# Kernel optimization log

Hardware: AMD Instinct MI355X
Metric: run time of the kernel (lower is better)

Reference implementation:

```python
"""Two-layer interleaved hybrid decoder trunk.

Layer 0: pre-RMSNorm -> stick-breaking attention (strictly causal, no positional
         encoding) -> residual; pre-RMSNorm -> causal depthwise-conv gated MLP -> residual.
Layer 1: pre-RMSNorm -> DSA-style sparse attention (lightning indexer, top-k key
         gather, QK-norm + rotary, causal) -> residual; pre-RMSNorm -> conv gated MLP -> residual.

Input  x: (BATCH, SEQ, D_MODEL) float32
Output  : (BATCH, SEQ, D_MODEL)
"""
import math
import jax, jax.numpy as jnp
from jax import lax

D_MODEL = 2048
BATCH = 4
SEQ = 2048
DEPTH = 2

N_MIXERS = 2
N_HEADS = 16
HEAD_DIM = D_MODEL // N_HEADS
DSA_KV_HEADS = 4
DSA_GROUP = N_HEADS // DSA_KV_HEADS
IDX_HEADS = 16
IDX_DIM = 128
TOPK_MAX = 256
Q_BLOCK = 128
D_FF = 5632
CONV_WIDTH = 3
ROPE_THETA = 10000.0
NORM_EPS = 1e-6
N_A_LAYERS = (DEPTH + 1) // 2
N_B_LAYERS = DEPTH // 2

DSA_Q_COLS = N_HEADS * HEAD_DIM
DSA_KV_COLS = DSA_KV_HEADS * HEAD_DIM
DSA_QI_COLS = IDX_HEADS * IDX_DIM
DSA_KI_COLS = IDX_DIM
DSA_WI_COLS = IDX_HEADS
DSA_IN_COLS = DSA_Q_COLS + 2 * DSA_KV_COLS + DSA_QI_COLS + DSA_KI_COLS + DSA_WI_COLS


def _rmsnorm(x, g):
    xf = x.astype(jnp.float32)
    y = xf * lax.rsqrt(jnp.mean(xf * xf, axis=-1, keepdims=True) + NORM_EPS)
    return (y * g.astype(jnp.float32)).astype(x.dtype)


def _rope_tables(seq_len, dim):
    inv_freq = 1.0 / (ROPE_THETA ** (jnp.arange(0, dim, 2, dtype=jnp.float32) / dim))
    ang = jnp.arange(seq_len, dtype=jnp.float32)[:, None] * inv_freq[None, :]
    return jnp.cos(ang), jnp.sin(ang)


def _rope(x, cos, sin):
    half = x.shape[-1] // 2
    shp = (x.shape[1],) + (1,) * (x.ndim - 3) + (half,)
    c = cos.reshape(shp).astype(x.dtype)
    s = sin.reshape(shp).astype(x.dtype)
    x1, x2 = x[..., :half], x[..., half:]
    return jnp.concatenate([x1 * c - x2 * s, x2 * c + x1 * s], axis=-1)


def _stick_breaking_attention(h, w_qkv, w_o):
    B, S, _ = h.shape
    qkv = (h @ w_qkv).reshape(B, S, 3, N_HEADS, HEAD_DIM)
    q = qkv[:, :, 0].transpose(0, 2, 1, 3)
    k = qkv[:, :, 1].transpose(0, 2, 1, 3)
    v = qkv[:, :, 2].transpose(0, 2, 1, 3)
    nb = S // Q_BLOCK
    q_blocks = q.reshape(B, N_HEADS, nb, Q_BLOCK, HEAD_DIM).transpose(2, 0, 1, 3, 4)
    s_pos = jnp.arange(S)
    scale = 1.0 / math.sqrt(HEAD_DIM)

    def one_block(args):
        qb, bi = args
        t_pos = bi * Q_BLOCK + jnp.arange(Q_BLOCK)
        z = jnp.einsum('bhtd,bhsd->bhts', qb, k).astype(jnp.float32) * scale
        mask = (s_pos[None, :] < t_pos[:, None])[None, None]
        neg_log_1m_beta = jnp.where(mask, jax.nn.softplus(z), 0.0)
        between = lax.cumsum(neg_log_1m_beta, axis=3, reverse=True) - neg_log_1m_beta
        log_a = jax.nn.log_sigmoid(z) - between
        a = jnp.where(mask, jnp.exp(log_a), 0.0)
        return jnp.einsum('bhts,bhsd->bhtd', a.astype(v.dtype), v)

    out = lax.map(one_block, (q_blocks, jnp.arange(nb)))
    out = out.transpose(1, 0, 3, 2, 4).reshape(B, S, N_HEADS * HEAD_DIM)
    return out @ w_o


def _dsa_attention(h, w_in, q_norm_g, k_norm_g, ik_norm_g, w_o):
    B, S, _ = h.shape
    proj = h @ w_in
    o0 = DSA_Q_COLS
    o1 = o0 + DSA_KV_COLS
    o2 = o1 + DSA_KV_COLS
    o3 = o2 + DSA_QI_COLS
    o4 = o3 + DSA_KI_COLS
    q = proj[..., :o0].reshape(B, S, N_HEADS, HEAD_DIM)
    k = proj[..., o0:o1].reshape(B, S, DSA_KV_HEADS, HEAD_DIM)
    v = proj[..., o1:o2].reshape(B, S, DSA_KV_HEADS, HEAD_DIM)
    qi = proj[..., o2:o3].reshape(B, S, IDX_HEADS, IDX_DIM)
    ki = proj[..., o3:o4]
    wi = proj[..., o4:]

    cos, sin = _rope_tables(S, HEAD_DIM)
    q = _rope(_rmsnorm(q, q_norm_g), cos, sin)
    k = _rope(_rmsnorm(k, k_norm_g), cos, sin)
    cos_i, sin_i = _rope_tables(S, IDX_DIM)
    qi = _rope(qi, cos_i, sin_i)
    ki = _rope(_rmsnorm(ki, ik_norm_g), cos_i, sin_i)

    topk = min(TOPK_MAX, S // 4)
    nb = S // Q_BLOCK
    q_b = q.reshape(B, nb, Q_BLOCK, N_HEADS, HEAD_DIM).swapaxes(0, 1)
    qi_b = qi.reshape(B, nb, Q_BLOCK, IDX_HEADS, IDX_DIM).swapaxes(0, 1)
    wi_b = wi.reshape(B, nb, Q_BLOCK, IDX_HEADS).swapaxes(0, 1)
    s_pos = jnp.arange(S)
    b_idx = jnp.arange(B)[:, None, None]
    idx_scale = 1.0 / math.sqrt(IDX_DIM)
    head_w_scale = 1.0 / math.sqrt(IDX_HEADS)
    attn_scale = 1.0 / math.sqrt(HEAD_DIM)

    def one_block(args):
        qb, qib, wib, bi = args
        t_pos = bi * Q_BLOCK + jnp.arange(Q_BLOCK)
        logits = jnp.einsum('bthe,bse->bths', qib, ki).astype(jnp.float32) * idx_scale
        score = jnp.einsum('bths,bth->bts', jax.nn.relu(logits),
                           wib.astype(jnp.float32)) * head_w_scale
        admissible = (s_pos[None, :] <= t_pos[:, None])[None]
        score = jnp.where(admissible, score, -jnp.inf)
        _, sel = lax.top_k(score, topk)
        k_sel = k[b_idx, sel]
        v_sel = v[b_idx, sel]
        valid = sel <= t_pos[None, :, None]
        qg = qb.reshape(B, Q_BLOCK, DSA_KV_HEADS, DSA_GROUP, HEAD_DIM)
        s = jnp.einsum('btgrd,btkgd->btgrk', qg, k_sel).astype(jnp.float32) * attn_scale
        s = jnp.where(valid[:, :, None, None, :], s, -jnp.inf)
        p = jax.nn.softmax(s, axis=-1)
        o = jnp.einsum('btgrk,btkgd->btgrd', p.astype(v.dtype), v_sel)
        return o.reshape(B, Q_BLOCK, N_HEADS * HEAD_DIM)

    out = lax.map(one_block, (q_b, qi_b, wi_b, jnp.arange(nb)))
    out = out.swapaxes(0, 1).reshape(B, S, N_HEADS * HEAD_DIM)
    return out @ w_o


def _conv_ffn(h, w_up, conv_w, conv_b, w_down):
    u = h @ w_up
    S = u.shape[1]
    up = jnp.pad(u, ((0, 0), (CONV_WIDTH - 1, 0), (0, 0)))
    c = conv_b
    for j in range(CONV_WIDTH):
        c = c + up[:, j:j + S] * conv_w[j]
    gate, val = jnp.split(c, 2, axis=-1)
    return (jax.nn.silu(gate) * val) @ w_down


def setup_inputs(seed: int = 0) -> dict:
    key = jax.random.key(seed)
    ks = jax.random.split(key, 16)
    f32 = jnp.float32

    def nrm(k, shape, fan_in):
        return jax.random.normal(k, shape, f32) * (fan_in ** -0.5)

    def gain(k, shape):
        return 1.0 + 0.02 * jax.random.normal(k, shape, f32)

    return {
        "x": jax.random.normal(ks[0], (BATCH, SEQ, D_MODEL), f32),
        "attn_norm_g": gain(ks[1], (DEPTH, D_MODEL)),
        "ffn_norm_g": gain(ks[2], (DEPTH, D_MODEL)),
        "sb_w_qkv": nrm(ks[3], (N_A_LAYERS, D_MODEL, 3 * N_HEADS * HEAD_DIM), D_MODEL),
        "sb_w_o": nrm(ks[4], (N_A_LAYERS, N_HEADS * HEAD_DIM, D_MODEL), N_HEADS * HEAD_DIM),
        "dsa_w_in": nrm(ks[5], (N_B_LAYERS, D_MODEL, DSA_IN_COLS), D_MODEL),
        "dsa_q_norm_g": gain(ks[6], (N_B_LAYERS, HEAD_DIM)),
        "dsa_k_norm_g": gain(ks[7], (N_B_LAYERS, HEAD_DIM)),
        "dsa_ik_norm_g": gain(ks[8], (N_B_LAYERS, IDX_DIM)),
        "dsa_w_o": nrm(ks[9], (N_B_LAYERS, N_HEADS * HEAD_DIM, D_MODEL), N_HEADS * HEAD_DIM),
        "ffn_w_up": nrm(ks[10], (DEPTH, D_MODEL, 2 * D_FF), D_MODEL),
        "ffn_conv_w": nrm(ks[11], (DEPTH, CONV_WIDTH, 2 * D_FF), CONV_WIDTH),
        "ffn_conv_b": 0.01 * jax.random.normal(ks[12], (DEPTH, 2 * D_FF), f32),
        "ffn_w_down": nrm(ks[13], (DEPTH, D_FF, D_MODEL), D_FF),
    }


def reference(x, attn_norm_g, ffn_norm_g, sb_w_qkv, sb_w_o, dsa_w_in, dsa_q_norm_g,
              dsa_k_norm_g, dsa_ik_norm_g, dsa_w_o, ffn_w_up, ffn_conv_w, ffn_conv_b,
              ffn_w_down):
    for i in range(DEPTH):
        h = _rmsnorm(x, attn_norm_g[i])
        j = i // N_MIXERS
        if i % N_MIXERS == 0:
            mix = _stick_breaking_attention(h, sb_w_qkv[j], sb_w_o[j])
        else:
            mix = _dsa_attention(h, dsa_w_in[j], dsa_q_norm_g[j], dsa_k_norm_g[j],
                                 dsa_ik_norm_g[j], dsa_w_o[j])
        x = x + mix
        h = _rmsnorm(x, ffn_norm_g[i])
        x = x + _conv_ffn(h, ffn_w_up[i], ffn_conv_w[i], ffn_conv_b[i], ffn_w_down[i])
    return x
```

## Files before the change

kernel.hip:

```cpp
#include <hip/hip_runtime.h>
#include <hip/hip_cooperative_groups.h>
#include <cstdio>
#include <cstdint>
namespace cg = cooperative_groups;

#ifndef MK_ONE_LAUNCH
#define MK_ONE_LAUNCH 1
#endif

#define LAS __attribute__((address_space(3)))
typedef unsigned short bf16_t;
typedef short bf16x8 __attribute__((ext_vector_type(8)));
typedef short s16x4 __attribute__((ext_vector_type(4)));
typedef float f32x4 __attribute__((ext_vector_type(4)));
typedef float f32x2 __attribute__((ext_vector_type(2)));
typedef float f32x16 __attribute__((ext_vector_type(16)));
typedef unsigned u32x4 __attribute__((ext_vector_type(4)));
typedef unsigned u32x2 __attribute__((ext_vector_type(2)));
typedef __bf16 bf16x2_t __attribute__((ext_vector_type(2)));

constexpr int BATCH = 4, SEQ = 2048, DM = 2048, NH = 16, HD = 128, MTOK = BATCH * SEQ;
constexpr int FF = 5632, NUP = 2 * FF, NQKV = 3 * DM;
constexpr int KVH = 4, NIN = 5264, NINP = 5376;
constexpr int TOPK = 256;
constexpr float NORM_EPS = 1e-6f;
constexpr float LOG2E = 1.4426950408889634f;
constexpr float QSCALE = 0.08838834764831845f * LOG2E;

constexpr size_t MiB = 1u << 20;
constexpr size_t WS_WQKV = 0, WS_WO0 = 24 * MiB, WS_WIN = 32 * MiB, WS_WO1 = 53 * MiB, WS_WUP = 61 * MiB  , WS_WDN = 149 * MiB  ;
constexpr size_t WS_GAIN = 197 * MiB + 512 * 1024  ;
constexpr size_t WS_ROPE = 193 * MiB  , WS_PART = 194 * MiB, WS_MASK = 195 * MiB, WS_WI = 197 * MiB, WS_KI = 198 * MiB;
constexpr size_t WS_XB = 200 * MiB, WS_X1 = 232 * MiB, WS_X2 = 296 * MiB;
constexpr size_t WS_SCR = 360 * MiB;
constexpr size_t WS_U = WS_SCR, WS_ACT = WS_SCR + 176 * MiB;
constexpr size_t WS_Q = WS_SCR, WS_K = WS_SCR + 32 * MiB, WS_VT = WS_SCR + 64 * MiB, WS_O = WS_SCR + 96 * MiB, WS_QI = WS_SCR + 128 * MiB, WS_KD = WS_SCR + 160 * MiB, WS_VTD = WS_SCR + 168 * MiB;
constexpr size_t WS_CTL = WS_ACT + 88 * MiB, CTL_BYTES = 65536;
constexpr size_t WS_END = WS_CTL + CTL_BYTES;

constexpr int LDS_EPI = 131072;
constexpr int LDS_MISC = LDS_EPI + 8192;
constexpr int LDS_BYTES = 147456;

__device__ __forceinline__ unsigned pk2(float lo, float hi) { f32x2 v = {lo, hi}; bf16x2_t b = __builtin_convertvector(v, bf16x2_t); return __builtin_bit_cast(unsigned, b); }
__device__ __forceinline__ bf16_t f2bf(float f) { return (bf16_t)(pk2(f, 0.f) & 0xffffu); }
__device__ __forceinline__ int crow(int r, int hi) { return (r & 3) + 8 * (r >> 2) + 4 * hi; }
__device__ __forceinline__ bf16x8 pack8(const f32x16& p, int b) {
    u32x4 w; w.x = pk2(p[b], p[b + 1]); w.y = pk2(p[b + 2], p[b + 3]); w.z = pk2(p[b + 4], p[b + 5]); w.w = pk2(p[b + 6], p[b + 7]);
    return __builtin_bit_cast(bf16x8, w);
}
__device__ __forceinline__ float swap_sum(float v) { auto rr = __builtin_amdgcn_permlane32_swap(__float_as_uint(v), __float_as_uint(v), false, false); return __uint_as_float(rr[0]) + __uint_as_float(rr[1]); }
__device__ __forceinline__ float swap_max(float v) { auto rr = __builtin_amdgcn_permlane32_swap(__float_as_uint(v), __float_as_uint(v), false, false); return fmaxf(__uint_as_float(rr[0]), __uint_as_float(rr[1])); }
__device__ __forceinline__ float wave_sum(float v) {
#pragma unroll
    for (int o = 1; o < 64; o <<= 1) v += __shfl_xor(v, o);
    return v;
}
__device__ __forceinline__ float row_rstd(const float* part, int row, int fq) {
// ... 407 lines not shown
    }
};

enum { WM_PLAIN = 0, WM_UP = 1, WM_IN = 2 };
__device__ __forceinline__ int colmap(int kind, int np) {
    if (kind == WM_UP) { const int pn = np >> 8, bj = (np >> 7) & 1, q = np & 127; return bj * FF + 128 * pn + q; }
    if (kind == WM_IN) { const int hh = np >> 7, p = np & 127, d = 16 * (p >> 5) + (p & 15) + 64 * ((p >> 4) & 1);
        if (hh < 41) return hh * 128 + d; return (p < 16) ? (5248 + p) : -1; }
    return np;
}
struct WJ { const float* W; const float* gain; bf16_t* WT; int K, N, NP, kind, local; };
__device__ __forceinline__ void tr_load(const WJ& j, int lane, f32x4 (&v)[16]) {
    const int nblk = j.NP / 64, kb = j.local / nblk, nb = j.local - kb * nblk, k0 = 64 * kb, n0 = 64 * nb;
    const int src = colmap(j.kind, n0 + 4 * (lane & 15)), rg = lane >> 4;
    const float* p = j.W + (size_t)(k0 + rg) * j.N + (src >= 0 ? src : 0);
#pragma unroll
    for (int i = 0; i < 16; ++i) { v[i] = *(const f32x4*)(p + (size_t)(4 * i) * j.N); if (src < 0) v[i] = (f32x4){0.f, 0.f, 0.f, 0.f}; }
}
__device__ __forceinline__ void tr_process(const WJ& j, int lane, const f32x4 (&v)[16], LAS float* scr) {
    const int nblk = j.NP / 64, kb = j.local / nblk, nb = j.local - kb * nblk, k0 = 64 * kb, n0 = 64 * nb;
    const int rg = lane >> 4, cg = lane & 15;
    float gl = 1.0f; if (j.gain) gl = j.gain[k0 + lane];
#pragma unroll
    for (int i = 0; i < 16; ++i) { const int kk = 4 * i + rg; const float g = __shfl(gl, kk); LAS float* d = scr + kk * 65 + 4 * cg;
        d[0] = v[i][0] * g; d[1] = v[i][1] * g; d[2] = v[i][2] * g; d[3] = v[i][3] * g; }
    asm volatile("s_waitcnt lgkmcnt(0)" ::: "memory");
    const int c = lane & 7;
#pragma unroll
    for (int jj = 0; jj < 8; ++jj) { const int n = (lane >> 3) + 8 * jj; const LAS float* s = scr + (8 * c) * 65 + n;
        u32x4 o; o.x = pk2(s[0 * 65], s[1 * 65]); o.y = pk2(s[2 * 65], s[3 * 65]); o.z = pk2(s[4 * 65], s[5 * 65]); o.w = pk2(s[6 * 65], s[7 * 65]);
        *(u32x4*)(j.WT + (size_t)(n0 + n) * j.K + k0 + 8 * c) = o; }
    asm volatile("s_waitcnt lgkmcnt(0)" ::: "memory");
}

struct Args {
    const float* x; const float* attn_g; const float* ffn_g; const float* w_qkv; const float* w_o0; const float* w_in;
    const float* qn_g; const float* kn_g; const float* ikn_g; const float* w_o1; const float* w_up; const float* conv_w; const float* conv_b; const float* w_down;
    float* out; unsigned char* ws; int ph_lo, ph_hi;
};

constexpr int WI0 = 32 * 96, WI1 = WI0 + 32 * 32, WI2 = WI1 + 32 * 84, WI3 = WI2 + 32 * 32, WI4 = WI3 + 32 * 176, WI5 = WI4 + 32 * 176, WI6 = WI5 + 88 * 32, WI7 = WI6 + 88 * 32;
__device__ __forceinline__ WJ wj_decode(const Args& a, int it) {
    unsigned char* ws = a.ws; WJ j;
    if (it < WI0)      j = WJ{a.w_qkv, nullptr, (bf16_t*)(ws + WS_WQKV), DM, NQKV, NQKV, WM_PLAIN, it};
    else if (it < WI1) j = WJ{a.w_o0, nullptr, (bf16_t*)(ws + WS_WO0), DM, DM, DM, WM_PLAIN, it - WI0};
    else if (it < WI2) j = WJ{a.w_in, a.attn_g + DM, (bf16_t*)(ws + WS_WIN), DM, NIN, NINP, WM_IN, it - WI1};
    else if (it < WI3) j = WJ{a.w_o1, nullptr, (bf16_t*)(ws + WS_WO1), DM, DM, DM, WM_PLAIN, it - WI2};
    else if (it < WI4) j = WJ{a.w_up, a.ffn_g, (bf16_t*)(ws + WS_WUP), DM, NUP, NUP, WM_UP, it - WI3};
    else if (it < WI5) j = WJ{a.w_up + (size_t)DM * NUP, a.ffn_g + DM, (bf16_t*)(ws + WS_WUP + 44 * MiB), DM, NUP, NUP, WM_UP, it - WI4};
    else if (it < WI6) j = WJ{a.w_down, nullptr, (bf16_t*)(ws + WS_WDN), FF, DM, DM, WM_PLAIN, it - WI5};
    else               j = WJ{a.w_down + (size_t)FF * DM, nullptr, (bf16_t*)(ws + WS_WDN + 22 * MiB), FF, DM, DM, WM_PLAIN, it - WI6};
    return j;
}
__device__ __forceinline__ void prologue_phase(const Args& a, LAS unsigned char* lds, int gw, int ngw, int wave, int lane) {
    unsigned char* ws = a.ws;
    LAS float* scr = (LAS float*)(lds + wave * 16640);
    {
        int it = gw;
        if (it < WI7) {
            f32x4 va[16], vb[16];
            WJ ja = wj_decode(a, it), jb = ja;
            tr_load(ja, lane, va);
            for (;;) {
                int nx = it + ngw; bool hn = nx < WI7;
                if (hn) { jb = wj_decode(a, nx); tr_load(jb, lane, vb); }
                tr_process(ja, lane, va, scr);
                if (!hn) break;
                it = nx; nx = it + ngw; hn = nx < WI7;
                if (hn) { ja = wj_decode(a, nx); tr_load(ja, lane, va); }
                tr_process(jb, lane, vb, scr);
                if (!hn) break;
                it = nx;
            }
        }
    }
    bf16_t* XB = (bf16_t*)(ws + WS_XB);
    for (int m = gw; m < MTOK; m += ngw) {
        const f32x4* xr = (const f32x4*)(a.x + (size_t)m * DM) + lane;
        f32x4 v[8]; float s = 0.f;
#pragma unroll
        for (int j = 0; j < 8; ++j) { v[j] = xr[64 * j]; s += (v[j].x * v[j].x + v[j].y * v[j].y) + (v[j].z * v[j].z + v[j].w * v[j].w); }
        const float rstd = 1.0f / sqrtf(wave_sum(s) * (1.0f / DM) + NORM_EPS);
        u32x2* o8 = (u32x2*)(XB + (size_t)m * DM) + lane;
#pragma unroll
        for (int j = 0; j < 8; ++j) { const f32x4 g = ((const f32x4*)a.attn_g)[lane + 64 * j]; u32x2 w; w.x = pk2(v[j].x * rstd * g.x, v[j].y * rstd * g.y); w.y = pk2(v[j].z * rstd * g.z, v[j].w * rstd * g.w); o8[64 * j] = w; }
    }
    if (gw == 0) { float* gn = (float*)(ws + WS_GAIN); for (int i = lane; i < 128; i += 64) { gn[i] = a.qn_g[i]; gn[128 + i] = a.kn_g[i]; gn[256 + i] = a.ikn_g[i]; } }
    float* rc = (float*)(ws + WS_ROPE); float* rsn = rc + SEQ * 64;
    for (int i = gw * 64 + lane; i < SEQ * 64; i += ngw * 64) {
        const int pos = i >> 6, fi = i & 63;
        const float inv_freq = (float)(1.0 / exp2((double)fi * (2.0 / 128.0) * 13.287712379549449));
        const float ang = (float)pos * inv_freq;
        const double x = (double)ang; const double kq = rint(x * 0.63661977236758134308);
        double r = __builtin_fma(-kq, 1.57079632679489655800e+00, x); r = __builtin_fma(-kq, 6.12323399573676603587e-17, r);
        const double r2 = r * r;
        double sp = -1.0 / 6227020800.0; sp = sp * r2 + 1.0 / 39916800.0; sp = sp * r2 - 1.0 / 362880.0; sp = sp * r2 + 1.0 / 5040.0; sp = sp * r2 - 1.0 / 120.0; sp = sp * r2 + 1.0 / 6.0; const double sv = r - r * r2 * sp;
        double cp = 1.0 / 87178291200.0; cp = cp * r2 - 1.0 / 479001600.0; cp = cp * r2 + 1.0 / 3628800.0; cp = cp * r2 - 1.0 / 40320.0; cp = cp * r2 + 1.0 / 720.0; cp = cp * r2 - 1.0 / 24.0; cp = cp * r2 + 0.5; const double cv = 1.0 - r2 * cp;
        const int q = ((int)kq) & 3;
        const double cs = (q == 0) ? cv : (q == 1) ? -sv : (q == 2) ? -cv : sv;
        const double sn = (q == 0) ? sv : (q == 1) ? cv : (q == 2) ? -sv : -cv;
        rc[i] = (float)cs; rsn[i] = (float)sn;
    }
}

constexpr float SB_EXIT = 220.0f;
__device__ __forceinline__ void sb_attn_phase(const bf16_t* __restrict__ Q, const bf16_t* __restrict__ K, const bf16_t* __restrict__ Vt, bf16_t* __restrict__ O, int gw, int ngw, int lane) {
    const int r = lane & 31, hh = lane >> 5;
    bf16x8 uf[2];
#pragma unroll
    for (int s2 = 0; s2 < 2; ++s2) { u32x4 w;
        unsigned e[8];
#pragma unroll
        for (int j = 0; j < 8; ++j) { const int key = 16 * s2 + 8 * (j >> 2) + 4 * hh + (j & 3); e[j] = (key >= r) ? 0x3f80u : 0u; }
        w.x = e[0] | (e[1] << 16); w.y = e[2] | (e[3] << 16); w.z = e[4] | (e[5] << 16); w.w = e[6] | (e[7] << 16); uf[s2] = __builtin_bit_cast(bf16x8, w); }
    for (int unit = gw; unit < BATCH * NH * 64; unit += ngw) {
        const int bh = unit >> 6, qt = 63 - (unit & 63), b = bh >> 4, h = bh & 15, q0 = qt * 32;
        const bf16_t* qp = Q + (size_t)(b * SEQ + q0 + r) * DM + h * HD + 8 * hh;
        bf16x8 qf[8];
#pragma unroll
        for (int s = 0; s < 8; ++s) qf[s] = *(const bf16x8*)(qp + 16 * s);
        f32x16 o[4];
#pragma unroll
        for (int d = 0; d < 4; ++d) o[d] = f32x16{};
        float carry = 0.f;
        const bf16_t* kbase = K + (size_t)(b * SEQ + r) * DM + h * HD + 8 * hh;
        const bf16_t* vbase = Vt + ((size_t)bh * HD + r) * SEQ + 4 * hh;
        for (int kt = qt; kt >= 0; --kt) {
            const int key0 = kt * 32;
// ... 190 lines not shown
        for (int d = 0; d < 4; ++d) { o[d] = __builtin_amdgcn_mfma_f32_32x32x16_bf16(vf[d][0], pa0, o[d], 0, 0, 0); o[d] = __builtin_amdgcn_mfma_f32_32x32x16_bf16(vf[d][1], pa1, o[d], 0, 0, 0); }
    }
    const float linv = 1.0f / swap_sum(lrun);
    bf16_t* op = O + (size_t)(b * SEQ + q0 + r) * DM + h * HD + 4 * hh;
#pragma unroll
    for (int d = 0; d < 4; ++d)
#pragma unroll
        for (int gq = 0; gq < 4; ++gq) { u32x2 w; w.x = pk2(o[d][4 * gq] * linv, o[d][4 * gq + 1] * linv); w.y = pk2(o[d][4 * gq + 2] * linv, o[d][4 * gq + 3] * linv); *(u32x2*)(op + 32 * d + 8 * gq) = w; }
}


constexpr int KSTR = 272, VSTR = 136, KTILE_B = 64 * KSTR, VTILE_B = 128 * VSTR, KVBUF_B = KTILE_B + VTILE_B;
struct KVStage {
    u32x4 k[2], v[2];
    __device__ __forceinline__ void load(const unsigned char* kg, size_t kstride, const unsigned char* vg, size_t vstride, int tid) {
#pragma unroll
        for (int i = 0; i < 2; ++i) { const int c = tid + 512 * i; k[i] = *(const u32x4*)(kg + (size_t)(c >> 4) * kstride + (c & 15) * 16); v[i] = *(const u32x4*)(vg + (size_t)(c >> 3) * vstride + (c & 7) * 16); }
    }
    __device__ __forceinline__ void store(LAS unsigned char* buf, int tid) const {
#pragma unroll
        for (int i = 0; i < 2; ++i) { const int c = tid + 512 * i;
            *(LAS u32x4*)(buf + (c >> 4) * KSTR + (c & 15) * 16) = k[i];
            LAS unsigned char* vp = buf + KTILE_B + (c >> 3) * VSTR + (c & 7) * 16;
            *(LAS u32x2*)vp = (u32x2){v[i].x, v[i].y}; *(LAS u32x2*)(vp + 8) = (u32x2){v[i].z, v[i].w}; }
    }
};

__device__ __forceinline__ void dsa_attn_block(const bf16_t* __restrict__ QD, const bf16_t* __restrict__ KD, const bf16_t* __restrict__ VTD, const unsigned* __restrict__ MASK, bf16_t* __restrict__ O,
                                               LAS unsigned char* lds, int b, int g, int qb64, int wave, int lane, int tid) {
    const int r = lane & 31, hh = lane >> 5, h = 4 * g + (wave & 3), q0 = 64 * qb64 + 32 * (wave >> 2);
    LAS unsigned char* qlds = lds + 2 * KVBUF_B + wave * (32 * KSTR);
    { const unsigned char* qg = (const unsigned char*)(QD + (size_t)(b * SEQ + q0) * DM + h * HD);
        u32x4 t[8];
#pragma unroll
        for (int i = 0; i < 8; ++i) { const int c = lane + 64 * i; t[i] = *(const u32x4*)(qg + (size_t)(c >> 4) * (DM * 2) + (c & 15) * 16); }
#pragma unroll
        for (int i = 0; i < 8; ++i) { const int c = lane + 64 * i; *(LAS u32x4*)(qlds + (c >> 4) * KSTR + (c & 15) * 16) = t[i]; }
        asm volatile("s_waitcnt lgkmcnt(0)" ::: "memory"); }
    const LAS unsigned char* qfp = qlds + r * KSTR + 16 * hh;
    f32x16 o[4];
#pragma unroll
    for (int d = 0; d < 4; ++d) o[d] = f32x16{};
    float mrun = -1e30f, lrun = 0.f;
    const unsigned char* kg = (const unsigned char*)(KD + (size_t)(b * SEQ) * (KVH * HD) + g * HD);
    const unsigned char* vg = (const unsigned char*)(VTD + (size_t)(b * KVH + g) * HD * SEQ);
    const unsigned long long* mrow = (const unsigned long long*)(MASK + (size_t)(b * SEQ + q0 + r) * 64);
    KVStage sA, sB;
#define MA_LOAD(ST, t) ST.load(kg + (size_t)(t) * 64 * (KVH * HD * 2), KVH * HD * 2, vg + (size_t)(t) * 64 * 2, SEQ * 2, tid)
    MA_LOAD(sA, 0);
    sA.store(lds, tid);
    asm volatile("s_waitcnt lgkmcnt(0)" ::: "memory"); __builtin_amdgcn_s_barrier(); asm volatile("" ::: "memory");
    if (qb64 >= 1) MA_LOAD(sA, 1);
    if (qb64 >= 2) MA_LOAD(sB, 2);
    for (int kt = 0; kt <= qb64; ++kt) {
        LAS unsigned char* buf = lds + (kt & 1) * KVBUF_B;
        const unsigned long long mw = mrow[kt];
        const bool two = (64 * kt + 32) <= q0 + 31;
        f32x16 p0 = f32x16{}, p1 = f32x16{};
        { const LAS unsigned char* kp = buf + r * KSTR + 16 * hh;
            bf16x8 qf[8];
#pragma unroll
            for (int s = 0; s < 8; ++s) qf[s] = *(const LAS bf16x8*)(qfp + 32 * s);
#pragma unroll
            for (int s = 0; s < 8; ++s) p0 = __builtin_amdgcn_mfma_f32_32x32x16_bf16(*(const LAS bf16x8*)(kp + 32 * s), qf[s], p0, 0, 0, 0);
            if (two) {
#pragma unroll
                for (int s = 0; s < 8; ++s) p1 = __builtin_amdgcn_mfma_f32_32x32x16_bf16(*(const LAS bf16x8*)(kp + 32 * KSTR + 32 * s), qf[s], p1, 0, 0, 0); } }
        const unsigned m0 = ((unsigned)mw) >> (4 * hh), m1 = two ? (((unsigned)(mw >> 32)) >> (4 * hh)) : 0u;
        float tmax = -1e30f;
#pragma unroll
        for (int i = 0; i < 16; ++i) { const int kb = crow(i, 0); tmax = fmaxf(tmax, ((m0 >> kb) & 1u) ? p0[i] : -1e30f); tmax = fmaxf(tmax, ((m1 >> kb) & 1u) ? p1[i] : -1e30f); }
        tmax = swap_max(tmax);
        const float mnew = fmaxf(mrun, tmax), alpha = __builtin_amdgcn_exp2f(mrun - mnew);
        float ls = 0.f;
#pragma unroll
        for (int i = 0; i < 16; ++i) { const int kb = crow(i, 0);
            const float e0 = ((m0 >> kb) & 1u) ? __builtin_amdgcn_exp2f(p0[i] - mnew) : 0.f, e1 = ((m1 >> kb) & 1u) ? __builtin_amdgcn_exp2f(p1[i] - mnew) : 0.f;
            p0[i] = e0; p1[i] = e1; ls += e0 + e1; }
        lrun = lrun * alpha + ls; mrun = mnew;
#pragma unroll
        for (int d = 0; d < 4; ++d)
#pragma unroll
            for (int i = 0; i < 16; ++i) o[d][i] *= alpha;
        const bf16x8 pa0 = pack8(p0, 0), pa1 = pack8(p0, 8), pa2 = pack8(p1, 0), pa3 = pack8(p1, 8);
        const LAS unsigned char* vb = buf + KTILE_B + r * VSTR + 8 * hh;
#pragma unroll
        for (int d = 0; d < 4; ++d) {
            const LAS unsigned char* vp = vb + 32 * d * VSTR;
#define VFRAG(ks) ({ const s16x4 lo_ = *(const LAS s16x4*)(vp + 32 * (ks)), hi_ = *(const LAS s16x4*)(vp + 32 * (ks) + 16); (bf16x8){lo_[0], lo_[1], lo_[2], lo_[3], hi_[0], hi_[1], hi_[2], hi_[3]}; })
            o[d] = __builtin_amdgcn_mfma_f32_32x32x16_bf16(VFRAG(0), pa0, o[d], 0, 0, 0);
            o[d] = __builtin_amdgcn_mfma_f32_32x32x16_bf16(VFRAG(1), pa1, o[d], 0, 0, 0);
            if (two) { o[d] = __builtin_amdgcn_mfma_f32_32x32x16_bf16(VFRAG(2), pa2, o[d], 0, 0, 0);
                       o[d] = __builtin_amdgcn_mfma_f32_32x32x16_bf16(VFRAG(3), pa3, o[d], 0, 0, 0); }
#undef VFRAG
        }
        if (kt & 1) { if (kt + 1 <= qb64) sB.store(lds + ((kt + 1) & 1) * KVBUF_B, tid); if (kt + 3 <= qb64) MA_LOAD(sB, kt + 3); }
        else        { if (kt + 1 <= qb64) sA.store(lds + ((kt + 1) & 1) * KVBUF_B, tid); if (kt + 3 <= qb64) MA_LOAD(sA, kt + 3); }
        asm volatile("s_waitcnt lgkmcnt(0)" ::: "memory"); __builtin_amdgcn_s_barrier(); asm volatile("" ::: "memory");
    }
#undef MA_LOAD
    asm volatile("s_waitcnt vmcnt(0)" ::: "memory");
    const float linv = 1.0f / swap_sum(lrun);
    bf16_t* op = O + (size_t)(b * SEQ + q0 + r) * DM + h * HD + 4 * hh;
#pragma unroll
    for (int d = 0; d < 4; ++d)
#pragma unroll
        for (int gq = 0; gq < 4; ++gq) { u32x2 w; w.x = pk2(o[d][4 * gq] * linv, o[d][4 * gq + 1] * linv); w.y = pk2(o[d][4 * gq + 2] * linv, o[d][4 * gq + 3] * linv); *(u32x2*)(op + 32 * d + 8 * gq) = w; }
}


__device__ __forceinline__ void sb_subtile(const LAS unsigned char* kp, const LAS unsigned char* vb, const bf16x8 (&qf)[8], const bf16x8 (&uf)[2], f32x16 (&o)[4], float& carry, bool diag, int rm) {
    f32x16 p = f32x16{};
#pragma unroll
    for (int s = 0; s < 8; ++s) p = __builtin_amdgcn_mfma_f32_32x32x16_bf16(*(const LAS bf16x8*)(kp + 32 * s), qf[s], p, 0, 0, 0);
    f32x16 sp;
#pragma unroll
    for (int i = 0; i < 16; ++i) { const float z = p[i]; float v = fmaxf(z, 0.f) + __builtin_amdgcn_logf(1.0f + __builtin_amdgcn_exp2f(-fabsf(z)));
        if (diag && crow(i, 0) >= rm) v = 0.f; sp[i] = v; }
    f32x16 c;
#pragma unroll
    for (int i = 0; i < 16; ++i) c[i] = carry;
    c = __builtin_amdgcn_mfma_f32_32x32x16_bf16(uf[0], pack8(sp, 0), c, 0, 0, 0);
    c = __builtin_amdgcn_mfma_f32_32x32x16_bf16(uf[1], pack8(sp, 8), c, 0, 0, 0);
#pragma unroll
    for (int i = 0; i < 16; ++i) { float v = __builtin_amdgcn_exp2f(p[i] - c[i]); if (diag && crow(i, 0) >= rm) v = 0.f; p[i] = v; }
    carry = swap_max(c[0]);
    const bf16x8 pa0 = pack8(p, 0), pa1 = pack8(p, 8);
#pragma unroll
    for (int d = 0; d < 4; ++d) { const LAS unsigned char* vp = vb + 32 * d * VSTR;
        const s16x4 l0 = *(const LAS s16x4*)vp, h0 = *(const LAS s16x4*)(vp + 16), l1 = *(const LAS s16x4*)(vp + 32), h1 = *(const LAS s16x4*)(vp + 48);
        o[d] = __builtin_amdgcn_mfma_f32_32x32x16_bf16((bf16x8){l0[0], l0[1], l0[2], l0[3], h0[0], h0[1], h0[2], h0[3]}, pa0, o[d], 0, 0, 0);
        o[d] = __builtin_amdgcn_mfma_f32_32x32x16_bf16((bf16x8){l1[0], l1[1], l1[2], l1[3], h1[0], h1[1], h1[2], h1[3]}, pa1, o[d], 0, 0, 0); }
}
__device__ __forceinline__ void sb_attn_block(const bf16_t* __restrict__ Q, const bf16_t* __restrict__ K, const bf16_t* __restrict__ Vt, bf16_t* __restrict__ O, LAS unsigned char* lds,
                                              int bh, int qblk, int wave, int lane, int tid) {
    const int r = lane & 31, hh = lane >> 5, b = bh >> 4, h = bh & 15, q0 = qblk * 256 + wave * 32, rm = r - 4 * hh;
// ... 142 lines not shown
            if (key0 <= t0 + 15) {
                const LAS unsigned char* kp = buf + (32 * j + r) * KSTR + 16 * hh;
                f32x16 c = f32x16{};
#pragma unroll
                for (int s = 0; s < 8; ++s) c = __builtin_amdgcn_mfma_f32_32x32x16_bf16(af[s], *(const LAS bf16x8*)(kp + 32 * s), c, 0, 0, 0);
                float s0 = 0.f, s1 = 0.f;
#pragma unroll
                for (int i = 0; i < 8; ++i) { s0 += wv[i] * fmaxf(c[i], 0.f); s1 += wv[i + 8] * fmaxf(c[i + 8], 0.f); }
                const float t0s = swap_sum(s0), t1s = swap_sum(s1);
                const int key = key0 + r;
                float v = (hh ? t1s : t0s) + 0.0f;
                if (key > tq) v = -INFINITY;
                myrow[key] = v; } }
        if (kt & 1) { if (kt + 1 < ntile) sB.store(lds + ((kt + 1) & 1) * KIBUF_B, tid); if (kt + 3 < ntile) sB.load(kg + (size_t)(kt + 3) * 128 * (HD * 2), tid); }
        else        { if (kt + 1 < ntile) sA.store(lds + ((kt + 1) & 1) * KIBUF_B, tid); if (kt + 3 < ntile) sA.load(kg + (size_t)(kt + 3) * 128 * (HD * 2), tid); }
        asm volatile("s_waitcnt lgkmcnt(0)" ::: "memory"); __builtin_amdgcn_s_barrier(); asm volatile("" ::: "memory");
    }
    asm volatile("s_waitcnt vmcnt(0)" ::: "memory");
    { const float* rowa = SC + ((size_t)(b * 128 + qb16) * 16 + 2 * wave) * SEQ;
      unsigned* mrowa = MASK + (size_t)(b * SEQ + tw) * 64;
      select_two(rowa, rowa + SEQ, tw, mrowa, mrowa + 64, lane); }
}

constexpr int N_PHASES = 12;
__global__ void __launch_bounds__(512, 2) fwd_kernel(Args a) {
    extern __shared__ __attribute__((aligned(16))) unsigned char lds_raw[];
    LAS unsigned char* lds = (LAS unsigned char*)lds_raw;
    cg::grid_group grid = cg::this_grid();
    const int tid = threadIdx.x, lane = tid & 63, wave = __builtin_amdgcn_readfirstlane(tid >> 6);
    const int G = gridDim.x, bx = blockIdx.x;
    const int gw = bx * 8 + wave, ngw = G * 8;
    unsigned char* ws = a.ws;
    const int lo = a.ph_lo, hi = a.ph_hi;
#ifndef REP_PHASE
#define REP_PHASE -1
#endif
#ifndef REP_COUNT
#define REP_COUNT 1
#endif
#define IN(k) (lo <= (k) && (k) < hi)
#define GSYNC(k) do { if ((k) == 0) grid.sync(); else xcd_barrier(xbar); } while (0)
#define SEAM(k) do { if (IN(k) && IN((k) + 1)) GSYNC(k); } while (0)
#define REPS(k) for (int rep_ = 0; rep_ < ((k) == REP_PHASE ? REP_COUNT : 1); ++rep_, (void)(((k) == REP_PHASE && rep_ < REP_COUNT) ? (xcd_barrier(xbar), 0) : 0))
    bf16_t* XB = (bf16_t*)(ws + WS_XB); float* X1 = (float*)(ws + WS_X1); float* X2 = (float*)(ws + WS_X2); float* PART = (float*)(ws + WS_PART);
    bf16_t* Qb = (bf16_t*)(ws + WS_Q); bf16_t* Kb = (bf16_t*)(ws + WS_K); bf16_t* Vtb = (bf16_t*)(ws + WS_VT); bf16_t* Ob = (bf16_t*)(ws + WS_O);
    bf16_t* QIb = (bf16_t*)(ws + WS_QI); bf16_t* KDb = (bf16_t*)(ws + WS_KD); bf16_t* VTDb = (bf16_t*)(ws + WS_VTD); bf16_t* KIb = (bf16_t*)(ws + WS_KI);
    float* WIb = (float*)(ws + WS_WI); unsigned* MASKb = (unsigned*)(ws + WS_MASK);
    bf16_t* ACTb = (bf16_t*)(ws + WS_ACT);
    const float* ropeC = (const float*)(ws + WS_ROPE); const float* ropeS = ropeC + SEQ * 64;

    if (tid < 16) ((volatile LAS unsigned*)(lds + LDS_MISC))[tid] = 0u;
    __syncthreads();
    XcdBarrier xbar = xcd_barrier_post((unsigned*)(ws + WS_CTL), (volatile LAS unsigned*)(lds + LDS_MISC) + 8);
    if (IN(0)) REPS(0) { prologue_phase(a, lds, gw, ngw, wave, lane); }
    SEAM(0);
    if (IN(1)) REPS(1) {
        pg8::Gemm g{XB, (const bf16_t*)(ws + WS_WQKV), MTOK, NQKV, DM}; pg8::StaticOrder S; S.init(MTOK, NQKV, G, bx);
        EpiQKV E{ws};
        pg8::gemm_phase<EpiQKV, pg8::StaticOrder, true, true>(lds, g, S, E);
    }
    SEAM(1);
    if (IN(2)) REPS(2) { for (int unit = bx; unit < BATCH * NH * 8; unit += G) sb_attn_block(Qb, Kb, Vtb, Ob, lds, unit >> 3, 7 - (unit & 7), wave, lane, tid); }
    SEAM(2);
    if (IN(3)) REPS(3) {
        pg8::Gemm g{Ob, (const bf16_t*)(ws + WS_WO0), MTOK, DM, DM}; pg8::StaticOrder S; S.init(MTOK, DM, G, bx);
        EpiRes E{a.x, X1, XB, PART};
        pg8::gemm_phase<EpiRes, pg8::StaticOrder, true, true>(lds, g, S, E);
    }
    SEAM(3);
    if (IN(4)) REPS(4) {
        pg8::Gemm g{XB, (const bf16_t*)(ws + WS_WUP), MTOK, NUP, DM, 254, -2}; pg8::StaticOrder S; S.init_tiles(33, NUP / 256, G, bx);
        EpiUpConv E{ACTb, PART, a.conv_w, a.conv_b, (LAS float*)(lds + LDS_EPI)};
        pg8::gemm_phase<EpiUpConv, pg8::StaticOrder, true, true>(lds, g, S, E);
    }
    SEAM(4);
    if (IN(5)) REPS(5) {
        pg8::Gemm g{ACTb, (const bf16_t*)(ws + WS_WDN), MTOK, DM, FF}; pg8::StaticOrder S; S.init(MTOK, DM, G, bx);
        EpiRes E{X1, X2, XB, PART};
        pg8::gemm_phase<EpiRes, pg8::StaticOrder, true, true>(lds, g, S, E);
    }
    SEAM(5);
    if (IN(6)) REPS(6) {
        pg8::Gemm g{XB, (const bf16_t*)(ws + WS_WIN), MTOK, NINP, DM}; pg8::StaticOrder S; S.init(MTOK, NINP, G, bx);
        EpiDsaIn E{ws, (LAS float*)(lds + LDS_EPI)};
        pg8::gemm_phase<EpiDsaIn, pg8::StaticOrder, true, true>(lds, g, S, E);
    }
    SEAM(6);
    if (IN(7)) REPS(7) {
        for (int pr = bx; pr < 256; pr += G) { const int b = pr >> 6, p = pr & 63;
            for (int half = 0; half < 2; ++half) indexer_block(QIb, KIb, WIb, MASKb, (float*)(ws + WS_ACT), lds, b, half ? p : 127 - p, wave, lane, tid); }
    }
    SEAM(7);
    if (IN(8)) REPS(8) {
        for (int pr = bx; pr < 256; pr += G) { const int b = pr >> 6, g = (pr >> 4) & 3, p = pr & 15;
            for (int half = 0; half < 2; ++half) dsa_attn_block(Qb, KDb, VTDb, MASKb, Ob, lds, b, g, half ? p : 31 - p, wave, lane, tid); }
    }
    SEAM(8);
    if (IN(9)) REPS(9) {
        pg8::Gemm g{Ob, (const bf16_t*)(ws + WS_WO1), MTOK, DM, DM}; pg8::StaticOrder S; S.init(MTOK, DM, G, bx);
        EpiRes E{X2, X1, XB, PART};
        pg8::gemm_phase<EpiRes, pg8::StaticOrder, true, true>(lds, g, S, E);
    }
    SEAM(9);
    if (IN(10)) REPS(10) {
        pg8::Gemm g{XB, (const bf16_t*)(ws + WS_WUP + 44 * MiB), MTOK, NUP, DM, 254, -2}; pg8::StaticOrder S; S.init_tiles(33, NUP / 256, G, bx);
        EpiUpConv E{ACTb, PART, a.conv_w + 3 * NUP, a.conv_b + NUP, (LAS float*)(lds + LDS_EPI)};
        pg8::gemm_phase<EpiUpConv, pg8::StaticOrder, true, true>(lds, g, S, E);
    }
    SEAM(10);
    if (IN(11)) REPS(11) {
        pg8::Gemm g{ACTb, (const bf16_t*)(ws + WS_WDN + 22 * MiB), MTOK, DM, FF}; pg8::StaticOrder S; S.init(MTOK, DM, G, bx);
        EpiRes E{X1, a.out, nullptr, nullptr};
        pg8::gemm_phase<EpiRes, pg8::StaticOrder, true, true>(lds, g, S, E);
    }
#undef IN
#undef SEAM
}

extern "C" void kernel_launch(void* const* d_in, const int* in_sizes, int n_in, void* d_out, int out_size, void* d_ws, size_t ws_size, hipStream_t stream) {
    static int grid = 0;
    if (grid == 0) {
        if (n_in != 14 || out_size != MTOK * DM || ws_size < WS_END) { fprintf(stderr, "kernel_launch: unexpected shapes (n_in %d out %d ws %zu)\n", n_in, out_size, ws_size); grid = -1; return; }
        int dev = 0, cus = 0, per_cu = 0;
        hipGetDevice(&dev); hipDeviceGetAttribute(&cus, hipDeviceAttributeMultiprocessorCount, dev);
        if (hipFuncSetAttribute((const void*)fwd_kernel, hipFuncAttributeMaxDynamicSharedMemorySize, LDS_BYTES) != hipSuccess) { fprintf(stderr, "kernel_launch: hipFuncSetAttribute failed\n"); grid = -1; return; }
        if (hipOccupancyMaxActiveBlocksPerMultiprocessor(&per_cu, (const void*)fwd_kernel, 512, LDS_BYTES) != hipSuccess || per_cu < 1) { fprintf(stderr, "kernel_launch: occupancy query says %d\n", per_cu); per_cu = 1; }
        (void)hipGetLastError();
        grid = cus;
    }
    if (grid < 0) return;
    Args a{};
    a.x = (const float*)d_in[0]; a.attn_g = (const float*)d_in[1]; a.ffn_g = (const float*)d_in[2]; a.w_qkv = (const float*)d_in[3]; a.w_o0 = (const float*)d_in[4]; a.w_in = (const float*)d_in[5];
    a.qn_g = (const float*)d_in[6]; a.kn_g = (const float*)d_in[7]; a.ikn_g = (const float*)d_in[8]; a.w_o1 = (const float*)d_in[9]; a.w_up = (const float*)d_in[10]; a.conv_w = (const float*)d_in[11];
    a.conv_b = (const float*)d_in[12]; a.w_down = (const float*)d_in[13]; a.out = (float*)d_out; a.ws = (unsigned char*)d_ws;
    if (hipMemsetAsync((char*)d_ws + WS_CTL, 0, CTL_BYTES, stream) != hipSuccess) { fprintf(stderr, "kernel_launch: hipMemsetAsync failed\n"); return; }
#if MK_ONE_LAUNCH
    a.ph_lo = 0; a.ph_hi = N_PHASES;
    void* args[] = {&a};
    hipError_t e = hipLaunchCooperativeKernel((const void*)fwd_kernel, dim3(grid), dim3(512), args, LDS_BYTES, stream);
    if (e != hipSuccess) fprintf(stderr, "cooperative launch failed: %s (grid %d)\n", hipGetErrorString(e), grid);
#else
    for (int p = 0; p < N_PHASES; ++p) {
        a.ph_lo = p; a.ph_hi = p + 1;
        void* args[] = {&a};
        hipError_t e = hipLaunchCooperativeKernel((const void*)fwd_kernel, dim3(grid), dim3(512), args, LDS_BYTES, stream);
        if (e != hipSuccess) { fprintf(stderr, "launch %d failed: %s (grid %d)\n", p, hipGetErrorString(e), grid); break; }
    }
#endif
}
```

Before: 2.055 ms.

## Defer weight conversion into idle CUs of tail-limited GEMM phases; skip redundant rescale

Weight fp32-to-bf16 conversion for later layers' matrices is moved out of the prologue. It now runs on the CUs left idle by GEMM phases whose tile count does not fill the grid (up-proj, DSA input proj), so the prologue gets shorter and the conversion overlaps GEMM work. In DSA attention, the per-tile mask word is prefetched one iteration ahead, and the online-softmax rescale of the accumulators is skipped when no lane's running max increased. A host-side repeat-phase probe is also added under a non-default macro.

```diff
diff --git a/kernel.hip b/kernel.hip
--- a/kernel.hip
+++ b/kernel.hip
@@ -4,6 +4,12 @@
 #include <cstdint>
 namespace cg = cooperative_groups;
 
+#ifndef HOST_REP_PHASE
+#define HOST_REP_PHASE -1
+#endif
+#ifndef HOST_REP_EXTRA
+#define HOST_REP_EXTRA 0
+#endif
 #ifndef MK_ONE_LAUNCH
 #define MK_ONE_LAUNCH 1
 #endif
@@ -517,28 +523,40 @@
     else               j = WJ{a.w_down + (size_t)FF * DM, nullptr, (bf16_t*)(ws + WS_WDN + 22 * MiB), FF, DM, DM, WM_PLAIN, it - WI6};
     return j;
 }
-__device__ __forceinline__ void prologue_phase(const Args& a, LAS unsigned char* lds, int gw, int ngw, int wave, int lane) {
+__device__ __forceinline__ void convert_items(const Args& a, LAS float* scr, int lo, int hi, int vw, int nvw, int lane) {
+    int it = lo + vw;
+    if (it >= hi) return;
+    f32x4 va[16], vb[16];
+    WJ ja = wj_decode(a, it), jb = ja;
+    tr_load(ja, lane, va);
+    for (;;) {
+        int nx = it + nvw; bool hn = nx < hi;
+        if (hn) { jb = wj_decode(a, nx); tr_load(jb, lane, vb); }
+        tr_process(ja, lane, va, scr);
+        if (!hn) break;
+        it = nx; nx = it + nvw; hn = nx < hi;
+        if (hn) { ja = wj_decode(a, nx); tr_load(ja, lane, va); }
+        tr_process(jb, lane, vb, scr);
+        if (!hn) break;
+        it = nx;
+    }
+}
+struct Offload { int g_up, g_in; bool up0, in1, up1; };
+__device__ __forceinline__ Offload make_offload(int G) {
+    Offload o; const int u_up = 33 * (NUP / 256), u_in = (MTOK / 256) * (NINP / 256);
+    const int r_up = (u_up + G - 1) / G, r_in = (u_in + G - 1) / G;
+    o.g_up = (u_up + r_up - 1) / r_up; o.g_in = (u_in + r_in - 1) / r_in;
+    o.up0 = (G - o.g_up) >= 8; o.up1 = o.up0; o.in1 = (G - o.g_in) >= 16;
+    return o;
+}
+__device__ __forceinline__ void prologue_phase(const Args& a, LAS unsigned char* lds, int gw, int ngw, int wave, int lane, const Offload& offl) {
     unsigned char* ws = a.ws;
     LAS float* scr = (LAS float*)(lds + wave * 16640);
-    {
-        int it = gw;
-        if (it < WI7) {
-            f32x4 va[16], vb[16];
-            WJ ja = wj_decode(a, it), jb = ja;
-            tr_load(ja, lane, va);
-            for (;;) {
-                int nx = it + ngw; bool hn = nx < WI7;
-                if (hn) { jb = wj_decode(a, nx); tr_load(jb, lane, vb); }
-                tr_process(ja, lane, va, scr);
-                if (!hn) break;
-                it = nx; nx = it + ngw; hn = nx < WI7;
-                if (hn) { ja = wj_decode(a, nx); tr_load(ja, lane, va); }
-                tr_process(jb, lane, vb, scr);
-                if (!hn) break;
-                it = nx;
-            }
-        }
-    }
+    convert_items(a, scr, 0, WI1, gw, ngw, lane);
+    convert_items(a, scr, WI3, WI4, gw, ngw, lane);
+    if (!offl.up0) { convert_items(a, scr, WI5, WI6, gw, ngw, lane); convert_items(a, scr, WI1, WI2, gw, ngw, lane); }
+    if (!offl.in1) { convert_items(a, scr, WI2, WI3, gw, ngw, lane); convert_items(a, scr, WI4, WI5, gw, ngw, lane); }
+    if (!offl.up1) { convert_items(a, scr, WI6, WI7, gw, ngw, lane); }
     bf16_t* XB = (bf16_t*)(ws + WS_XB);
     for (int m = gw; m < MTOK; m += ngw) {
         const f32x4* xr = (const f32x4*)(a.x + (size_t)m * DM) + lane;
@@ -835,9 +853,11 @@
     asm volatile("s_waitcnt lgkmcnt(0)" ::: "memory"); __builtin_amdgcn_s_barrier(); asm volatile("" ::: "memory");
     if (qb64 >= 1) MA_LOAD(sA, 1);
     if (qb64 >= 2) MA_LOAD(sB, 2);
+    unsigned long long mw_next = mrow[0];
     for (int kt = 0; kt <= qb64; ++kt) {
         LAS unsigned char* buf = lds + (kt & 1) * KVBUF_B;
-        const unsigned long long mw = mrow[kt];
+        const unsigned long long mw = mw_next;
+        if (kt < qb64) mw_next = mrow[kt + 1];
         const bool two = (64 * kt + 32) <= q0 + 31;
         f32x16 p0 = f32x16{}, p1 = f32x16{};
         { const LAS unsigned char* kp = buf + r * KSTR + 16 * hh;
@@ -854,17 +874,21 @@
 #pragma unroll
         for (int i = 0; i < 16; ++i) { const int kb = crow(i, 0); tmax = fmaxf(tmax, ((m0 >> kb) & 1u) ? p0[i] : -1e30f); tmax = fmaxf(tmax, ((m1 >> kb) & 1u) ? p1[i] : -1e30f); }
         tmax = swap_max(tmax);
-        const float mnew = fmaxf(mrun, tmax), alpha = __builtin_amdgcn_exp2f(mrun - mnew);
+        const float mnew = fmaxf(mrun, tmax);
+        if (__any(mnew > mrun)) {
+            const float alpha = __builtin_amdgcn_exp2f(mrun - mnew);
+            lrun *= alpha;
+#pragma unroll
+            for (int d = 0; d < 4; ++d)
+#pragma unroll
+                for (int i = 0; i < 16; ++i) o[d][i] *= alpha;
+        }
         float ls = 0.f;
 #pragma unroll
         for (int i = 0; i < 16; ++i) { const int kb = crow(i, 0);
             const float e0 = ((m0 >> kb) & 1u) ? __builtin_amdgcn_exp2f(p0[i] - mnew) : 0.f, e1 = ((m1 >> kb) & 1u) ? __builtin_amdgcn_exp2f(p1[i] - mnew) : 0.f;
             p0[i] = e0; p1[i] = e1; ls += e0 + e1; }
-        lrun = lrun * alpha + ls; mrun = mnew;
-#pragma unroll
-        for (int d = 0; d < 4; ++d)
-#pragma unroll
-            for (int i = 0; i < 16; ++i) o[d][i] *= alpha;
+        lrun += ls; mrun = mnew;
         const bf16x8 pa0 = pack8(p0, 0), pa1 = pack8(p0, 8), pa2 = pack8(p1, 0), pa3 = pack8(p1, 8);
         const LAS unsigned char* vb = buf + KTILE_B + r * VSTR + 8 * hh;
 #pragma unroll
@@ -1113,7 +1137,8 @@
     if (tid < 16) ((volatile LAS unsigned*)(lds + LDS_MISC))[tid] = 0u;
     __syncthreads();
     XcdBarrier xbar = xcd_barrier_post((unsigned*)(ws + WS_CTL), (volatile LAS unsigned*)(lds + LDS_MISC) + 8);
-    if (IN(0)) REPS(0) { prologue_phase(a, lds, gw, ngw, wave, lane); }
+    const Offload offl = make_offload(G);
+    if (IN(0)) REPS(0) { prologue_phase(a, lds, gw, ngw, wave, lane, offl); }
     SEAM(0);
     if (IN(1)) REPS(1) {
         pg8::Gemm g{XB, (const bf16_t*)(ws + WS_WQKV), MTOK, NQKV, DM}; pg8::StaticOrder S; S.init(MTOK, NQKV, G, bx);
@@ -1130,9 +1155,13 @@
     }
     SEAM(3);
     if (IN(4)) REPS(4) {
-        pg8::Gemm g{XB, (const bf16_t*)(ws + WS_WUP), MTOK, NUP, DM, 254, -2}; pg8::StaticOrder S; S.init_tiles(33, NUP / 256, G, bx);
+        const int Gg = offl.up0 ? offl.g_up : G;
+        if (bx < Gg) {
+        pg8::Gemm g{XB, (const bf16_t*)(ws + WS_WUP), MTOK, NUP, DM, 254, -2}; pg8::StaticOrder S; S.init_tiles(33, NUP / 256, Gg, bx);
         EpiUpConv E{ACTb, PART, a.conv_w, a.conv_b, (LAS float*)(lds + LDS_EPI)};
         pg8::gemm_phase<EpiUpConv, pg8::StaticOrder, true, true>(lds, g, S, E);
+        } else { LAS float* scr = (LAS float*)(lds + wave * 16640); const int vw = (bx - Gg) * 8 + wave, nvw = (G - Gg) * 8;
+            convert_items(a, scr, WI5, WI6, vw, nvw, lane); convert_items(a, scr, WI1, WI2, vw, nvw, lane); }
     }
     SEAM(4);
     if (IN(5)) REPS(5) {
@@ -1142,9 +1171,13 @@
     }
     SEAM(5);
     if (IN(6)) REPS(6) {
-        pg8::Gemm g{XB, (const bf16_t*)(ws + WS_WIN), MTOK, NINP, DM}; pg8::StaticOrder S; S.init(MTOK, NINP, G, bx);
+        const int Gg = offl.in1 ? offl.g_in : G;
+        if (bx < Gg) {
+        pg8::Gemm g{XB, (const bf16_t*)(ws + WS_WIN), MTOK, NINP, DM}; pg8::StaticOrder S; S.init(MTOK, NINP, Gg, bx);
         EpiDsaIn E{ws, (LAS float*)(lds + LDS_EPI)};
         pg8::gemm_phase<EpiDsaIn, pg8::StaticOrder, true, true>(lds, g, S, E);
+        } else { LAS float* scr = (LAS float*)(lds + wave * 16640); const int vw = (bx - Gg) * 8 + wave, nvw = (G - Gg) * 8;
+            convert_items(a, scr, WI2, WI3, vw, nvw, lane); convert_items(a, scr, WI4, WI5, vw, nvw, lane); }
     }
     SEAM(6);
     if (IN(7)) REPS(7) {
@@ -1164,9 +1197,13 @@
     }
     SEAM(9);
     if (IN(10)) REPS(10) {
-        pg8::Gemm g{XB, (const bf16_t*)(ws + WS_WUP + 44 * MiB), MTOK, NUP, DM, 254, -2}; pg8::StaticOrder S; S.init_tiles(33, NUP / 256, G, bx);
+        const int Gg = offl.up1 ? offl.g_up : G;
+        if (bx < Gg) {
+        pg8::Gemm g{XB, (const bf16_t*)(ws + WS_WUP + 44 * MiB), MTOK, NUP, DM, 254, -2}; pg8::StaticOrder S; S.init_tiles(33, NUP / 256, Gg, bx);
         EpiUpConv E{ACTb, PART, a.conv_w + 3 * NUP, a.conv_b + NUP, (LAS float*)(lds + LDS_EPI)};
         pg8::gemm_phase<EpiUpConv, pg8::StaticOrder, true, true>(lds, g, S, E);
+        } else { LAS float* scr = (LAS float*)(lds + wave * 16640); const int vw = (bx - Gg) * 8 + wave, nvw = (G - Gg) * 8;
+            convert_items(a, scr, WI6, WI7, vw, nvw, lane); }
     }
     SEAM(10);
     if (IN(11)) REPS(11) {
@@ -1201,11 +1238,15 @@
     hipError_t e = hipLaunchCooperativeKernel((const void*)fwd_kernel, dim3(grid), dim3(512), args, LDS_BYTES, stream);
     if (e != hipSuccess) fprintf(stderr, "cooperative launch failed: %s (grid %d)\n", hipGetErrorString(e), grid);
 #else
-    for (int p = 0; p < N_PHASES; ++p) {
+    for (int pp = 0; pp < N_PHASES + HOST_REP_EXTRA; ++pp) {
+        const int p = pp < N_PHASES ? pp : -1;
+        if (p < 0) continue;
+        for (int hr = 0; hr < ((p == HOST_REP_PHASE) ? 1 + HOST_REP_EXTRA : 1); ++hr) {
         a.ph_lo = p; a.ph_hi = p + 1;
         void* args[] = {&a};
         hipError_t e = hipLaunchCooperativeKernel((const void*)fwd_kernel, dim3(grid), dim3(512), args, LDS_BYTES, stream);
         if (e != hipSuccess) { fprintf(stderr, "launch %d failed: %s (grid %d)\n", p, hipGetErrorString(e), grid); break; }
+        }
     }
 #endif
 }
```

New measurement: 2.029 ms. About the same (-1.3%).
